# Performance work log

Hardware: AMD Instinct MI355X
Metric: run time of the kernel (lower is better)

The kernel has to match this reference:

```python
import jax, jax.numpy as jnp
from jax import lax

D_MODEL = 2048
BATCH = 4
SEQ = 2048
DEPTH = 4

N_MIXERS = 3
N_ATTN_LAYERS = (DEPTH + 2) // 3
N_RWKV_LAYERS = (DEPTH + 1) // 3
N_CONV_LAYERS = DEPTH // 3
PLE_DIM = 256
NORM_EPS = 1e-6
NEG_INF = -1e30

ATTN_GROUPS = ((128, 1), (512, 4), (2048, 16))
N_GROUPS = 3
ATTN_HEADS = 16
ATTN_HEAD_DIM = D_MODEL // ATTN_HEADS
ATTN_BLOCK = 128

RWKV_HEAD_SIZE = 64
RWKV_HEADS = D_MODEL // RWKV_HEAD_SIZE
RWKV_DECAY_LORA = 96
RWKV_A_LORA = 96
RWKV_GATE_LORA = 256
RWKV_GN_EPS = 6.4e-4

CONV_WIDTH = 3

D_FF = 5632
FFN_CONV_WIDTH = 3


def rms_norm(x, g):
    xf = x.astype(jnp.float32)
    y = xf * lax.rsqrt(jnp.mean(xf * xf, axis=-1, keepdims=True) + NORM_EPS)
    return (y * g.astype(jnp.float32)).astype(x.dtype)


def causal_dwconv(u, w):
    width = w.shape[0]
    s = u.shape[1]
    up = jnp.pad(u, ((0, 0), (width - 1, 0), (0, 0)))
    y = up[:, 0:s] * w[0]
    for j in range(1, width):
        y = y + up[:, j:j + s] * w[j]
    return y


def alibi_slopes():
    n = N_GROUPS * ATTN_HEADS
    idx = jnp.arange(1, n + 1, dtype=jnp.float32)
    return (2.0 ** (-8.0 * idx / n)).reshape(N_GROUPS, ATTN_HEADS)


def dilated_window_attention(q, k, v, window, dilation, slopes):
    b, s, h, e = q.shape
    n_back = window // dilation
    L = s // dilation
    nb = -(-L // ATTN_BLOCK)
    Lp = nb * ATTN_BLOCK

    def to_blocks(t):
        t = t.reshape(b, L, dilation, h, e)
        t = jnp.pad(t, ((0, 0), (0, Lp - L), (0, 0), (0, 0), (0, 0)))
        return t.reshape(b, nb, ATTN_BLOCK, dilation, h, e)

    def with_prev(t):
        prev = jnp.pad(t, ((0, 0), (1, 0), (0, 0), (0, 0), (0, 0), (0, 0)))[:, :-1]
        return jnp.concatenate([prev, t], axis=2)

    qb = to_blocks(q)
    kw = with_prev(to_blocks(k))
    vw = with_prev(to_blocks(v))

    scale = ATTN_HEAD_DIM ** -0.5
    scores = jnp.einsum('bnqrhe,bnkrhe->bnrhqk', qb, kw,
                        preferred_element_type=jnp.float32) * scale
    qi = jnp.arange(ATTN_BLOCK)[:, None]
    kj = jnp.arange(2 * ATTN_BLOCK)[None, :]
    dist = qi + ATTN_BLOCK - kj
    first = (jnp.arange(nb) == 0)[:, None, None]
    valid = (dist >= 0) & (dist <= n_back) & jnp.logical_not(first & (kj < ATTN_BLOCK))
    bias = -(slopes.astype(jnp.float32)[:, None, None] * (dist * dilation).astype(jnp.float32)[None])
    scores = scores + bias[None, None, None]
    scores = jnp.where(valid[None, :, None, None], scores, NEG_INF)
    m = jnp.max(scores, axis=-1, keepdims=True)
    pr = jnp.exp(scores - m)
    denom = jnp.sum(pr, axis=-1, keepdims=True)
    out = jnp.einsum('bnrhqk,bnkrhe->bnqrhe', (pr / denom).astype(v.dtype), vw)
    lse = (m + jnp.log(denom))[..., 0]
    out = out.reshape(b, Lp, dilation, h, e)[:, :L].reshape(b, s, h, e)
    lse = lse.transpose(0, 1, 4, 2, 3).reshape(b, Lp, dilation, h)[:, :L].reshape(b, s, h)
    return out, lse


def attention_mixer(h, w_qkv, w_o, slopes):
    b, s, _ = h.shape
    qkv = (h @ w_qkv).reshape(b, s, N_GROUPS, 3, ATTN_HEADS, ATTN_HEAD_DIM)
    outs, lses = [], []
    for g, (window, dil) in enumerate(ATTN_GROUPS):
        o, l = dilated_window_attention(qkv[:, :, g, 0], qkv[:, :, g, 1], qkv[:, :, g, 2],
                                        window, dil, slopes[g])
        outs.append(o)
        lses.append(l)
    outs = jnp.stack(outs, 0)
    alpha = jax.nn.softmax(jnp.stack(lses, 0), axis=0)
    o = jnp.sum(alpha[..., None].astype(outs.dtype) * outs, axis=0)
    return o.reshape(b, s, ATTN_HEADS * ATTN_HEAD_DIM) @ w_o


def rwkv7_mixer(h, mu, w_rkv, w0, w_w1, w_w2, a0, w_a1, w_a2, w_g1, w_g2,
                k_k, k_a, r_k, ln_g, ln_b, w_o):
    b, s, d = h.shape
    H, N = RWKV_HEADS, RWKV_HEAD_SIZE
    xx = jnp.pad(h, ((0, 0), (1, 0), (0, 0)))[:, :-1] - h
    x_rkv = h[None] + xx[None] * mu[:3, None, None, :]
    xw = h + xx * mu[3]
    xa = h + xx * mu[4]
    xg = h + xx * mu[5]
    rkv = jnp.einsum('nbsd,nde->nbse', x_rkv, w_rkv)
    r, k, v = rkv[0], rkv[1], rkv[2]
    w_log = -jax.nn.softplus(-(w0 + jnp.tanh(xw @ w_w1) @ w_w2)) - 0.5
    a = jax.nn.sigmoid(a0 + (xa @ w_a1) @ w_a2)
    g = jax.nn.sigmoid(xg @ w_g1) @ w_g2

    kk = (k * k_k).reshape(b, s, H, N).astype(jnp.float32)
    kk = kk / jnp.maximum(jnp.sqrt(jnp.sum(kk * kk, axis=-1, keepdims=True)), 1e-12)
    k = k * (1 + (a - 1) * k_a)
    decay = jnp.exp(-jnp.exp(w_log.astype(jnp.float32)))

    rh = r.reshape(b, s, H, N)
    kh = k.reshape(b, s, H, N)
    vh = v.reshape(b, s, H, N)
    ah = a.reshape(b, s, H, N).astype(jnp.float32)

    def tm(t):
        return jnp.moveaxis(t.astype(jnp.float32), 1, 0)

    seq_in = (tm(rh), tm(decay.reshape(b, s, H, N)), tm(kh), tm(vh), tm(-kk), tm(kk * ah))

    def step(state, inp):
        r_t, w_t, k_t, v_t, a_t, b_t = inp
        sa = jnp.einsum('bhvk,bhk->bhv', state, a_t)
        state = (state * w_t[:, :, None, :] + sa[..., None] * b_t[:, :, None, :]
                 + v_t[..., None] * k_t[:, :, None, :])
        y_t = jnp.einsum('bhvk,bhk->bhv', state, r_t)
        return state, y_t

    state0 = jnp.zeros((b, H, N, N), jnp.float32)
    _, y = lax.scan(step, state0, seq_in)
    y = jnp.moveaxis(y, 0, 1)
    mean = jnp.mean(y, axis=-1, keepdims=True)
    var = jnp.mean(jnp.square(y - mean), axis=-1, keepdims=True)
    y = ((y - mean) * lax.rsqrt(var + RWKV_GN_EPS)).reshape(b, s, d)
    y = (y * ln_g.astype(jnp.float32) + ln_b.astype(jnp.float32)).astype(h.dtype)
    bonus = jnp.sum(rh * kh * r_k, axis=-1, keepdims=True) * vh
    y = y + bonus.reshape(b, s, d)
    return (y * g) @ w_o


def short_conv_mixer(h, w_in, conv_w, w_out):
    bcu = h @ w_in
    gate_b, gate_c, u = jnp.split(bcu, 3, axis=-1)
    y = causal_dwconv(gate_c * u, conv_w)
    return (gate_b * y) @ w_out


def conv_ffn(h, w_gu, conv_w, conv_b, w_down):
    gate, up = jnp.split(h @ w_gu, 2, axis=-1)
    gate = causal_dwconv(gate, conv_w) + conv_b
    return (jax.nn.silu(gate) * up) @ w_down


def setup_inputs(seed: int = 0) -> dict:
    key = jax.random.key(seed)
    ks = iter(jax.random.split(key, 64))
    f32 = jnp.float32
    D, F = D_MODEL, D_FF

    def nrm(shape, scale):
        return jax.random.normal(next(ks), shape, f32) * scale

    def gain(shape):
        return 1.0 + nrm(shape, 0.02)

    nA, nB, nC = N_ATTN_LAYERS, N_RWKV_LAYERS, N_CONV_LAYERS
    inp = {}
    inp['x'] = nrm((BATCH, SEQ, D), 1.0)
    inp['p'] = nrm((DEPTH, BATCH, SEQ, PLE_DIM), 1.0)
    inp['attn_norm'] = gain((nA, D))
    inp['attn_w_qkv'] = nrm((nA, D, N_GROUPS * 3 * ATTN_HEADS * ATTN_HEAD_DIM), D ** -0.5)
    inp['attn_w_o'] = nrm((nA, ATTN_HEADS * ATTN_HEAD_DIM, D), (ATTN_HEADS * ATTN_HEAD_DIM) ** -0.5)
    inp['rwkv_norm'] = gain((nB, D))
    inp['rwkv_mu'] = jax.random.uniform(next(ks), (nB, 6, D), f32)
    inp['rwkv_w_rkv'] = nrm((nB, 3, D, D), D ** -0.5)
    inp['rwkv_w0'] = jax.random.uniform(next(ks), (nB, D), f32, -6.0, -1.0)
    inp['rwkv_w_w1'] = nrm((nB, D, RWKV_DECAY_LORA), D ** -0.5)
    inp['rwkv_w_w2'] = nrm((nB, RWKV_DECAY_LORA, D), RWKV_DECAY_LORA ** -0.5)
    inp['rwkv_a0'] = nrm((nB, D), 0.1)
    inp['rwkv_w_a1'] = nrm((nB, D, RWKV_A_LORA), D ** -0.5)
    inp['rwkv_w_a2'] = nrm((nB, RWKV_A_LORA, D), RWKV_A_LORA ** -0.5)
    inp['rwkv_w_g1'] = nrm((nB, D, RWKV_GATE_LORA), D ** -0.5)
    inp['rwkv_w_g2'] = nrm((nB, RWKV_GATE_LORA, D), RWKV_GATE_LORA ** -0.5)
    inp['rwkv_k_k'] = 0.85 + nrm((nB, D), 0.02)
    inp['rwkv_k_a'] = 1.0 + nrm((nB, D), 0.02)
    inp['rwkv_r_k'] = nrm((nB, RWKV_HEADS, RWKV_HEAD_SIZE), 0.1)
    inp['rwkv_ln_g'] = gain((nB, D))
    inp['rwkv_ln_b'] = nrm((nB, D), 0.01)
    inp['rwkv_w_o'] = nrm((nB, D, D), D ** -0.5)
    inp['conv_norm'] = gain((nC, D))
    inp['conv_w_in'] = nrm((nC, D, 3 * D), D ** -0.5)
    inp['conv_w'] = nrm((nC, CONV_WIDTH, D), CONV_WIDTH ** -0.5)
    inp['conv_w_out'] = nrm((nC, D, D), D ** -0.5)
    inp['ffn_norm'] = gain((DEPTH, D))
    inp['ffn_w_gu'] = nrm((DEPTH, D, 2 * F), D ** -0.5)
    inp['ffn_conv_w'] = nrm((DEPTH, FFN_CONV_WIDTH, F), FFN_CONV_WIDTH ** -0.5)
    inp['ffn_conv_b'] = nrm((DEPTH, F), 0.01)
    inp['ffn_w_down'] = nrm((DEPTH, F, D), F ** -0.5)
    inp['ple_w_proj'] = nrm((DEPTH, PLE_DIM, D), PLE_DIM ** -0.5)
    inp['ple_norm'] = gain((DEPTH, D))
    inp['ple_w_gate'] = nrm((DEPTH, D, D), D ** -0.5)
    inp['final_norm'] = gain((D,))
    return inp


def reference(x, p, attn_norm, attn_w_qkv, attn_w_o,
              rwkv_norm, rwkv_mu, rwkv_w_rkv, rwkv_w0, rwkv_w_w1, rwkv_w_w2,
              rwkv_a0, rwkv_w_a1, rwkv_w_a2, rwkv_w_g1, rwkv_w_g2,
              rwkv_k_k, rwkv_k_a, rwkv_r_k, rwkv_ln_g, rwkv_ln_b, rwkv_w_o,
              conv_norm, conv_w_in, conv_w, conv_w_out,
              ffn_norm, ffn_w_gu, ffn_conv_w, ffn_conv_b, ffn_w_down,
              ple_w_proj, ple_norm, ple_w_gate, final_norm):
    slopes = alibi_slopes()
    for i in range(DEPTH):
        kind, j = i % N_MIXERS, i // N_MIXERS
        if kind == 0:
            h = rms_norm(x, attn_norm[j])
            x = x + attention_mixer(h, attn_w_qkv[j], attn_w_o[j], slopes)
        elif kind == 1:
            h = rms_norm(x, rwkv_norm[j])
            x = x + rwkv7_mixer(h, rwkv_mu[j], rwkv_w_rkv[j], rwkv_w0[j], rwkv_w_w1[j], rwkv_w_w2[j],
                                rwkv_a0[j], rwkv_w_a1[j], rwkv_w_a2[j], rwkv_w_g1[j], rwkv_w_g2[j],
                                rwkv_k_k[j], rwkv_k_a[j], rwkv_r_k[j], rwkv_ln_g[j], rwkv_ln_b[j],
                                rwkv_w_o[j])
        else:
            h = rms_norm(x, conv_norm[j])
            x = x + short_conv_mixer(h, conv_w_in[j], conv_w[j], conv_w_out[j])
        h = rms_norm(x, ffn_norm[i])
        x = x + conv_ffn(h, ffn_w_gu[i], ffn_conv_w[i], ffn_conv_b[i], ffn_w_down[i])
        gate = jax.nn.sigmoid(rms_norm(x, ple_norm[i]) @ ple_w_gate[i])
        x = x + gate * (p[i] @ ple_w_proj[i])
    return rms_norm(x, final_norm)
```

## Files before the change

### kernel.hip

```cpp
#include <hip/hip_runtime.h>
#include <cstdio>
#include <cstdint>
__device__ __forceinline__ int fresh_lane() { int l; asm volatile("v_mbcnt_lo_u32_b32 %0, -1, 0\n\tv_mbcnt_hi_u32_b32 %0, -1, %0" : "=v"(l)); return l; }
#ifndef MK_PER_PHASE
#define MK_PER_PHASE 0
#endif
namespace pg8 {
#define PG8_LAS __attribute__((address_space(3)))
typedef unsigned short bf16_t;
typedef short bf16x8 __attribute__((ext_vector_type(8)));
typedef float f32x4 __attribute__((ext_vector_type(4)));
typedef unsigned u32x4 __attribute__((ext_vector_type(4)));
constexpr int BM = 256, BK = 64, HALF = 128, HTB = HALF * BK * 2  , STAGE_BYTES = 8 * HTB, NXCD = 8, WGM = 8;

__host__ __device__ __forceinline__ int lds_byte(int r, int c) { const int st = (r >> 4) * 2 + (c >> 5), rr = r & 15, cc = c & 31, ob = rr * 64 + cc * 2; return st * 1024 + (ob ^ (((ob >> 9) & 1) << 5)); }
__host__ __device__ __forceinline__ void stage_rc(int b, int& R, int& C) { const int st = b / 1024, sb = b % 1024, swz = sb ^ (((sb >> 9) & 1) << 5); R = (st >> 1) * 16 + swz / 64; C = (st & 1) * 32 + (swz % 64) / 2; }
__host__ __device__ __forceinline__ int perm32(int rho) { const int n = rho >> 4, i = rho & 15; return 8 * (i >> 2) + 4 * n + (i & 3); }

struct Unit { int pm, pn; };
struct Gemm { const bf16_t* A; const bf16_t* Bt; int M, N, K; size_t a_stride; int grp, nsplit;
    __device__ __forceinline__ int asel(int pn) const { return pn < nsplit ? pn / grp : pn - nsplit + nsplit / grp; } };

struct StaticOrder {
    int nM, nN, nwg, G, c;
    __host__ __device__ void init(int M, int N, int G_, int c_) { nM = M / BM; nN = N / BM; nwg = nM * nN; G = G_; c = c_; }
    __host__ __device__ bool next(int i, Unit& u) const {
        const long L = (long)i * G + c; if (L >= nwg) return false;
        int wgid = (int)L; { const int q = nwg / NXCD, r = nwg % NXCD, xcd = wgid % NXCD, off = wgid / NXCD; wgid = (xcd < r ? xcd * (q + 1) : r * (q + 1) + (xcd - r) * q) + off; }
        const int nig = WGM * nN, gid = wgid / nig, fm = gid * WGM, gsz = (nM - fm) < WGM ? (nM - fm) : WGM;
        u.pm = fm + ((wgid % nig) % gsz); u.pn = (wgid % nig) / gsz; return true;
    }
    __device__ __forceinline__ void a_ready(const Unit&) const {}
    __device__ __forceinline__ void done(const Unit&) const {}
};

__device__ __forceinline__ unsigned cvt_pk_bf16(float lo, float hi) { unsigned r; asm volatile("v_cvt_pk_bf16_f32 %0, %1, %2" : "=v"(r) : "v"(lo), "v"(hi)); return r; }
typedef float f32x2 __attribute__((ext_vector_type(2)));
typedef unsigned u32x2 __attribute__((ext_vector_type(2)));
constexpr int DM = 2048;
constexpr int NPART = 32;
__device__ __forceinline__ float bf2f(unsigned short b) { return __uint_as_float(((unsigned)b) << 16); }
__device__ __forceinline__ float fast_sigmoid(float z) { return __builtin_amdgcn_rcpf(1.0f + __expf(-z)); }

__device__ __forceinline__ void rows_rstd(const float* ssq, int row0, int fq, float (&rs)[2][4]) {
#pragma unroll
    for (int ai = 0; ai < 2; ++ai)
#pragma unroll
        for (int m = 0; m < 4; ++m) { const f32x4* p = (const f32x4*)(ssq + (size_t)(row0 + ai * HALF + m * 16) * NPART + fq * 8); const f32x4 a = p[0], b = p[1];
            float s = ((a[0] + a[1]) + (a[2] + a[3])) + ((b[0] + b[1]) + (b[2] + b[3])); s += __shfl_xor(s, 16); s += __shfl_xor(s, 32);
            rs[ai][m] = __builtin_amdgcn_rsqf(s * (1.0f / (float)DM) + 1e-6f); }
}

template <bool SCALE> struct EpiScaleBf16 {
    static constexpr bool PERM = true, AFTER_DRAIN = false;
    bf16_t* O; int ldc; const float* ssq; int split_cols; size_t split_stride;
    __device__ __forceinline__ void operator()(const f32x4 (&acc)[2][2][4][2], const Unit& u, int wr, int wc, int fr, int fq) const {
        const int row0 = u.pm * BM + wr * 64 + fr; int colt = u.pn * BM; bf16_t* base = O;
        if (split_cols) { const int t = colt / split_cols; base += (size_t)t * split_stride; colt -= t * split_cols; }
        const int col0 = colt + wc * 32 + 8 * fq;
        float rs[2][4];
        if (SCALE) rows_rstd(ssq, row0, fq, rs);
#pragma unroll
        for (int ai = 0; ai < 2; ++ai)
#pragma unroll
            for (int m = 0; m < 4; ++m) { bf16_t* rowp = base + (size_t)(row0 + ai * HALF + m * 16) * ldc + col0; const float sc = SCALE ? rs[ai][m] : 1.0f;
#pragma unroll
                for (int bj = 0; bj < 2; ++bj) { const f32x4 v0 = acc[ai][bj][m][0] * sc, v1 = acc[ai][bj][m][1] * sc;
                    u32x4 w; w.x = cvt_pk_bf16(v0[0], v0[1]); w.y = cvt_pk_bf16(v0[2], v0[3]); w.z = cvt_pk_bf16(v1[0], v1[1]); w.w = cvt_pk_bf16(v1[2], v1[3]);
                    *(u32x4*)(rowp + bj * HALF) = w; } }
    }
};

#define EPI_STORE_X(v, o) do { *(f32x4*)(X + (o)) = (v); u32x2 w_; w_.x = cvt_pk_bf16((v)[0], (v)[1]); w_.y = cvt_pk_bf16((v)[2], (v)[3]); *(u32x2*)(XB + (o)) = w_; \
        ss += ((v)[0] * (v)[0] + (v)[1] * (v)[1]) + ((v)[2] * (v)[2] + (v)[3] * (v)[3]); } while (0)

struct EpiResid {
    static constexpr bool PERM = false, AFTER_DRAIN = false;
    const float* base; float* X; bf16_t* XB; float* SSQ;
    __device__ __forceinline__ void operator()(const f32x4 (&acc)[2][2][4][2], const Unit& u, int wr, int wc, int fr, int fq) const {
        const int row0 = u.pm * BM + wr * 64 + fr, col0 = u.pn * BM + wc * 32 + 4 * fq;
#pragma unroll
        for (int ai = 0; ai < 2; ++ai)
#pragma unroll
            for (int m = 0; m < 4; ++m) { const int r = row0 + ai * HALF + m * 16; const size_t off = (size_t)r * DM + col0; float ss = 0.f;
#pragma unroll
                for (int bj = 0; bj < 2; ++bj)
// ... 312 lines not shown
        unsigned* bar = b.bar;
        __builtin_amdgcn_s_waitcnt(0);
        unsigned nloc = b.st[0], nx = b.st[1];
        if (nloc == 0u) { xcd_barrier_complete(bar, b.x, nloc, nx); b.st[0] = nloc; b.st[1] = nx; }
        const unsigned old = xb_add(&bar[XB_XSUB(b.x)], 1u);
        const unsigned gen = old / nloc;
        if (old + 1u == (gen + 1u) * nloc) {
            __builtin_amdgcn_fence(__ATOMIC_RELEASE, "agent");
            asm volatile("s_waitcnt vmcnt(0)" ::: "memory");
            const unsigned og = xb_add(&bar[XB_TOP], 1u);
            const unsigned tg = og / nx;
            if (og + 1u == (tg + 1u) * nx) xb_add(&bar[XB_TOPGEN], 1u);
            else XB_SPIN(xb_ld(&bar[XB_TOPGEN]) == tg, bar);
            __builtin_amdgcn_fence(__ATOMIC_ACQUIRE, "agent");
            xb_add(&bar[XB_XGEN(b.x)], 1u);
            asm volatile("s_waitcnt vmcnt(0)" ::: "memory");
        } else {
            XB_SPIN(xb_ld(&bar[XB_XGEN(b.x)]) == gen, bar);
            __builtin_amdgcn_fence(__ATOMIC_ACQUIRE, "agent");
            asm volatile("s_waitcnt vmcnt(0)" ::: "memory");
        }
    }
    __syncthreads();
}


struct Params { const float* in[35]; float* out; unsigned char* wsp; int lo, hi; };
struct Frame {
    LAS unsigned char* lds;
    int tid, lane;
    int wave;
    int vcu, G;
    __device__ __forceinline__ void ids() { lane = fresh_lane(); tid = wave * 64 + lane; }
};
constexpr int PTR_OFF = RING_BYTES + 1024;
__device__ __forceinline__ const float* in_ptr(const Frame& F, int idx) {
    const LAS unsigned* p = (const LAS unsigned*)(F.lds + PTR_OFF) + 2 * idx; const unsigned lo = __builtin_amdgcn_readfirstlane(p[0]), hi = __builtin_amdgcn_readfirstlane(p[1]);
    return (const float*)(const GAS float*)(size_t)(((unsigned long long)hi << 32) | lo); }
#define T_OUT 35
#define T_WS 36
enum { I_X = 0, I_P, I_ATTN_NORM, I_ATTN_WQKV, I_ATTN_WO, I_RWKV_NORM, I_RWKV_MU, I_RWKV_WRKV, I_RWKV_W0, I_RWKV_WW1, I_RWKV_WW2, I_RWKV_A0, I_RWKV_WA1, I_RWKV_WA2, I_RWKV_WG1, I_RWKV_WG2,
       I_RWKV_KK, I_RWKV_KA, I_RWKV_RK, I_RWKV_LNG, I_RWKV_LNB, I_RWKV_WO, I_CONV_NORM, I_CONV_WIN, I_CONV_W, I_CONV_WOUT, I_FFN_NORM, I_FFN_WGU, I_FFN_CONVW, I_FFN_CONVB, I_FFN_WDOWN,
       I_PLE_WPROJ, I_PLE_NORM, I_PLE_WGATE, I_FINAL_NORM };

struct MatI { int in_idx; long long src_off; int gain_idx; int gain_off; long long dst_off; int K, N, Kp, Np; };
#define MAT(ii, so, gi, go, dof, K_, N_, Kp_, Np_) { ii, (long long)(so), gi, go, (long long)(dof), K_, N_, Kp_, Np_ }
__device__ const MatI kMats[] = {
    MAT(I_ATTN_WQKV, 0, I_ATTN_NORM, 0, WS_WQKV, D, NQKV, D, NQKV),
    MAT(I_ATTN_WQKV, (long long)D * NQKV, I_ATTN_NORM, D, WS_WQKV + 72 * MiB, D, NQKV, D, NQKV),
    MAT(I_ATTN_WO, 0, -1, 0, WS_WAO, D, D, D, D),
    MAT(I_ATTN_WO, (long long)D * D, -1, 0, WS_WAO + 8 * MiB, D, D, D, D),
    MAT(I_RWKV_WRKV, 0, -1, 0, WS_WR1, D, D, D, D),
    MAT(I_RWKV_WRKV, (long long)D * D, -1, 0, WS_WR1 + (size_t)2048 * D * 2, D, D, D, D),
    MAT(I_RWKV_WRKV, 2ll * D * D, -1, 0, WS_WR1 + (size_t)4096 * D * 2, D, D, D, D),
    MAT(I_RWKV_WW1, 0, -1, 0, WS_WR1 + (size_t)6144 * D * 2, D, 96, D, 256),
    MAT(I_RWKV_WA1, 0, -1, 0, WS_WR1 + (size_t)6400 * D * 2, D, 96, D, 256),
    MAT(I_RWKV_WG1, 0, -1, 0, WS_WR1 + (size_t)6656 * D * 2, D, 256, D, 256),
    MAT(I_RWKV_WW2, 0, -1, 0, WS_WR2, 96, D, 256, D),
    MAT(I_RWKV_WA2, 0, -1, 0, WS_WR2 + (size_t)2048 * 256 * 2, 96, D, 256, D),
    MAT(I_RWKV_WG2, 0, -1, 0, WS_WR2 + (size_t)4096 * 256 * 2, 256, D, 256, D),
    MAT(I_RWKV_WO, 0, -1, 0, WS_WRO, D, D, D, D),
    MAT(I_CONV_WIN, 0, I_CONV_NORM, 0, WS_WCIN, D, 3 * D, D, 3 * D),
    MAT(I_CONV_WOUT, 0, -1, 0, WS_WCOUT, D, D, D, D),
    MAT(I_FFN_WGU, 0ll * D * 2 * FF, I_FFN_NORM, 0 * D, WS_WGU + 0 * 44 * MiB, D, 2 * FF, D, 2 * FF),
    MAT(I_FFN_WGU, 1ll * D * 2 * FF, I_FFN_NORM, 1 * D, WS_WGU + 1 * 44 * MiB, D, 2 * FF, D, 2 * FF),
    MAT(I_FFN_WGU, 2ll * D * 2 * FF, I_FFN_NORM, 2 * D, WS_WGU + 2 * 44 * MiB, D, 2 * FF, D, 2 * FF),
    MAT(I_FFN_WGU, 3ll * D * 2 * FF, I_FFN_NORM, 3 * D, WS_WGU + 3 * 44 * MiB, D, 2 * FF, D, 2 * FF),
    MAT(I_FFN_WDOWN, 0ll * FF * D, -1, 0, WS_WDN + 0 * 22 * MiB, FF, D, FF, D),
    MAT(I_FFN_WDOWN, 1ll * FF * D, -1, 0, WS_WDN + 1 * 22 * MiB, FF, D, FF, D),
    MAT(I_FFN_WDOWN, 2ll * FF * D, -1, 0, WS_WDN + 2 * 22 * MiB, FF, D, FF, D),
    MAT(I_FFN_WDOWN, 3ll * FF * D, -1, 0, WS_WDN + 3 * 22 * MiB, FF, D, FF, D),
    MAT(I_PLE_WGATE, 0ll * D * D, I_PLE_NORM, 0 * D, WS_WPG + 0 * 8 * MiB, D, D, D, D),
    MAT(I_PLE_WGATE, 1ll * D * D, I_PLE_NORM, 1 * D, WS_WPG + 1 * 8 * MiB, D, D, D, D),
    MAT(I_PLE_WGATE, 2ll * D * D, I_PLE_NORM, 2 * D, WS_WPG + 2 * 8 * MiB, D, D, D, D),
    MAT(I_PLE_WGATE, 3ll * D * D, I_PLE_NORM, 3 * D, WS_WPG + 3 * 8 * MiB, D, D, D, D),
    MAT(I_PLE_WPROJ, 0ll * PLE * D, -1, 0, WS_WPP + 0 * MiB, PLE, D, PLE, D),
    MAT(I_PLE_WPROJ, 1ll * PLE * D, -1, 0, WS_WPP + 1 * MiB, PLE, D, PLE, D),
    MAT(I_PLE_WPROJ, 2ll * PLE * D, -1, 0, WS_WPP + 2 * MiB, PLE, D, PLE, D),
    MAT(I_PLE_WPROJ, 3ll * PLE * D, -1, 0, WS_WPP + 3 * MiB, PLE, D, PLE, D),
};
constexpr int NMAT = sizeof(kMats) / sizeof(kMats[0]);

__device__ __forceinline__ void conv_item(const float* W, const float* gain, int K, int N, int Kp, int Np, bf16* WT, LAS float* scr, int item, int lane) {
    const int nblk = Np / 32, kb = item / nblk, nb = item % nblk, k0 = 64 * kb, n0 = 32 * nb;
    const int n = n0 + (lane & 31);
#pragma unroll 8
    for (int i = 0; i < 32; ++i) { const int kk = 2 * i + (lane >> 5), k = k0 + kk; float v = 0.f;
        if (k < K && n < N) { v = W[(size_t)k * N + n]; if (gain) v *= gain[k]; }
        scr[kk * 33 + (lane & 31)] = v; }
    LDS_WAIT(); asm volatile("" ::: "memory");
    const int c = lane & 7;
#pragma unroll
    for (int j = 0; j < 4; ++j) { const int nn = (lane >> 3) + 8 * j; const LAS float* s = scr + (8 * c) * 33 + nn;
        v4u o; o.x = pk2(s[0 * 33], s[1 * 33]); o.y = pk2(s[2 * 33], s[3 * 33]); o.z = pk2(s[4 * 33], s[5 * 33]); o.w = pk2(s[6 * 33], s[7 * 33]);
        *(GAS v4u*)(WT + (size_t)(n0 + nn) * Kp + k0 + 8 * c) = o; }
    LDS_WAIT(); asm volatile("" ::: "memory");
}

__device__ __forceinline__ void p_prologue(Frame& F) {
    F.ids();
    unsigned char* const ws_ = (unsigned char*)in_ptr(F, T_WS);
    LAS float* scr = (LAS float*)(F.lds + F.wave * 16384);
    const int gw = F.vcu * NWAVES + F.wave, NGW = F.G * NWAVES;
    int it = gw, base = 0;
    for (int mi = 0; mi < NMAT; ++mi) {
        const MatI mt = kMats[mi]; const int cnt = (mt.Kp / 64) * (mt.Np / 32);
        const float* src = in_ptr(F, mt.in_idx) + mt.src_off; const float* gain = mt.gain_idx >= 0 ? in_ptr(F, mt.gain_idx) + mt.gain_off : nullptr; bf16* dst = (bf16*)(ws_ + mt.dst_off);
        while (it < base + cnt) { conv_item(src, gain, mt.K, mt.N, mt.Kp, mt.Np, dst, scr, it - base, F.lane); it += NGW; }
        base += cnt;
    }
    const float* x = in_ptr(F, I_X); bf16* xb = (bf16*)(ws_ + WS_XB); float* ssq = (float*)(ws_ + WS_SSQ);
    for (int m = gw; m < M; m += NGW) {
        const GAS f32x4* xr = (const GAS f32x4*)(x + (size_t)m * D) + F.lane; GAS v2u* o8 = (GAS v2u*)(xb + (size_t)m * D) + F.lane; float s = 0.f;
#pragma unroll
        for (int j = 0; j < 8; ++j) { const f32x4 v = xr[64 * j]; s += (v[0] * v[0] + v[1] * v[1]) + (v[2] * v[2] + v[3] * v[3]); v2u w; w.x = pk2(v[0], v[1]); w.y = pk2(v[2], v[3]); o8[64 * j] = w; }
        s = wave_sum(s);
        if (F.lane < 32) ssq[(size_t)m * 32 + F.lane] = F.lane == 0 ? s : 0.f;
    }
    const GAS f32x4* p4 = (const GAS f32x4*)in_ptr(F, I_P); GAS v2u* pb = (GAS v2u*)(ws_ + WS_PB);
    for (size_t i = (size_t)F.vcu * NTHR + F.tid; i < (size_t)DEPTH * M * PLE / 4; i += (size_t)F.G * NTHR) { const f32x4 v = p4[i]; v2u w; w.x = pk2(v[0], v[1]); w.y = pk2(v[2], v[3]); pb[i] = w; }
}

__device__ __forceinline__ int tokrow(int b, int v, int Lsh) { return b * SEQ + ((v & ((1 << Lsh) - 1)) << (11 - Lsh)) + (v >> Lsh); }
template <int OFF> __device__ __forceinline__ s16x4 tr_read(unsigned a) { s16x4 r; asm volatile("ds_read_b64_tr_b16 %0, %1 offset:%2" : "=&v"(r) : "v"(a), "i"(OFF) : "memory"); return r; }
constexpr int VROW = 320;

template <bool COMBINE>
__device__ __forceinline__ void attn_phase(Frame& F, const bf16* QKV, bf16* O12, float* LSE, bf16* MO) {
    F.ids();
    const unsigned ldsb = (unsigned)(size_t)F.lds;
    const int nunits = COMBINE ? NB * 16 * 8 : NB * 2 * 16 * 8;
    for (int u = F.vcu; u < nunits; u += F.G) {
        F.ids();
        const int lane = F.lane, ql = lane & 31, hh = lane >> 5;
        const int qblk = u & 7, h = (u >> 3) & 15, rest = u >> 7;
        const int gg = COMBINE ? 0 : 1 + (rest & 1), b = COMBINE ? rest : (rest >> 1);
        const int Lsh = gg == 0 ? 11 : (gg == 1 ? 9 : 7);
        const int q0 = qblk * 256, cs0 = (q0 >> Lsh) << Lsh, kv0 = (q0 - 128) > cs0 ? (q0 - 128) : cs0;
        const bf16* Qp = QKV + (size_t)gg * 6144 + h * 128; const bf16* Kp = Qp + 2048; const bf16* Vp = Qp + 4096;
        __syncthreads();
        for (int i = F.tid; i < (q0 + 256 - kv0) * 16; i += NTHR) { const int v = kv0 + (i >> 4), ch = i & 15;
            const v4u val = *(const GAS v4u*)(Vp + (size_t)tokrow(b, v, Lsh) * NQKV + ch * 8);
            *(LAS v4u*)(F.lds + (v - (q0 - 128)) * VROW + ch * 16) = val; }
        __syncthreads();
        const int qw0 = q0 + 32 * F.wave, cs = (qw0 >> Lsh) << Lsh;
        const int qrow = tokrow(b, qw0 + ql, Lsh);
        bf16x8 qf[8];
#pragma unroll
        for (int s = 0; s < 8; ++s) qf[s] = *(const GAS bf16x8*)(Qp + (size_t)qrow * NQKV + 16 * s + 8 * hh);
        f32x16 S[5];
#define LOADK(dst, kb_) do { const int ks_ = qw0 - 128 + 32 * (kb_); if (ks_ >= cs) { const bf16* kp_ = Kp + (size_t)tokrow(b, ks_ + ql, Lsh) * NQKV + 8 * hh; \
        _Pragma("unroll") for (int s_ = 0; s_ < 8; ++s_) dst[s_] = *(const GAS bf16x8*)(kp_ + 16 * s_); } } while (0)
#define QKBLK(kf_, kb_) do { _Pragma("unroll") for (int r_ = 0; r_ < 16; ++r_) S[kb_][r_] = 0.f; \
        if ((qw0 - 128 + 32 * (kb_)) >= cs) { _Pragma("unroll") for (int s_ = 0; s_ < 8; ++s_) S[kb_] = __builtin_amdgcn_mfma_f32_32x32x16_bf16(kf_[s_], qf[s_], S[kb_], 0, 0, 0); } \
        __builtin_amdgcn_sched_barrier(0); } while (0)
        {
            bf16x8 ka[8], kbf[8];
#pragma unroll
            for (int s_ = 0; s_ < 8; ++s_) { ka[s_] = (bf16x8){0, 0, 0, 0, 0, 0, 0, 0}; kbf[s_] = ka[s_]; }
            LOADK(ka, 0); __builtin_amdgcn_sched_barrier(0);
            LOADK(kbf, 1); QKBLK(ka, 0);
            LOADK(ka, 2); QKBLK(kbf, 1);
            LOADK(kbf, 3); QKBLK(ka, 2);
            LOADK(ka, 4); QKBLK(kbf, 3);
            QKBLK(ka, 4);
        }
#undef LOADK
#undef QKBLK
        const float c1 = 0.08838834764831845f * 1.4426950408889634f;
        const float sl2 = exp2f(-8.0f * (float)(gg * 16 + h + 1) / 48.0f) * (float)(1 << (11 - Lsh)) * 1.4426950408889634f;
        const float lb = -sl2 * (float)(ql - 4 * hh);
        float mx = -3.0e38f;
#pragma unroll
        for (int kb = 0; kb < 5; ++kb) { const bool live = (qw0 - 128 + 32 * kb) >= cs;
#pragma unroll
            for (int r = 0; r < 16; ++r) { const int cr = (r & 3) + 8 * (r >> 2);
                float sc = S[kb][r] * c1 + (sl2 * (float)(cr - 128 + 32 * kb) + lb);
                if (kb == 0) sc = (cr + 4 * hh >= ql) ? sc : -1.0e30f;
                if (kb == 4) sc = (cr + 4 * hh <= ql) ? sc : -1.0e30f;
                sc = live ? sc : -1.0e30f;
                S[kb][r] = sc; mx = fmaxf(mx, sc); } }
        mx = fmaxf(mx, __shfl_xor(mx, 32));
        float l = 0.f;
#pragma unroll
        for (int kb = 0; kb < 5; ++kb)
#pragma unroll
            for (int r = 0; r < 16; ++r) { const float p = __builtin_amdgcn_exp2f(S[kb][r] - mx); S[kb][r] = p; l += p; }
        l += __shfl_xor(l, 32);
        f32x16 o[4];
// ... 76 lines not shown
            *(GAS v4u*)(ACT + (size_t)(r0 + k) * FF + c) = pack8(o); }
    }
}
__device__ __forceinline__ void conv_mix_phase(Frame& F, const bf16* BCU, bf16* Z, const float* cw) {
    F.ids();
    constexpr int C8 = D / 8;
    const size_t total = (size_t)(M / 4) * C8;
    for (size_t i = (size_t)F.vcu * NTHR + F.tid; i < total; i += (size_t)F.G * NTHR) {
        const int rg = (int)(i / C8), c8 = (int)(i % C8), r0 = rg * 4, t0 = r0 & (SEQ - 1), c = c8 * 8;
        float w0[8], w1[8], w2[8];
#pragma unroll
        for (int j = 0; j < 8; ++j) { w0[j] = cw[c + j]; w1[j] = cw[D + c + j]; w2[j] = cw[2 * D + c + j]; }
        float cu[6][8];
#pragma unroll
        for (int k = 0; k < 6; ++k) { const int t = t0 - 2 + k;
            if (t >= 0) { float a[8], b2[8]; const bf16* rp = BCU + (size_t)(r0 - 2 + k) * (3 * D) + c; unpack8(*(const GAS v4u*)(rp + D), a); unpack8(*(const GAS v4u*)(rp + 2 * D), b2);
#pragma unroll
                for (int j = 0; j < 8; ++j) cu[k][j] = a[j] * b2[j]; }
            else {
#pragma unroll
                for (int j = 0; j < 8; ++j) cu[k][j] = 0.f; } }
#pragma unroll
        for (int k = 0; k < 4; ++k) { float gb[8], o[8]; unpack8(*(const GAS v4u*)(BCU + (size_t)(r0 + k) * (3 * D) + c), gb);
#pragma unroll
            for (int j = 0; j < 8; ++j) o[j] = gb[j] * (w0[j] * cu[k][j] + w1[j] * cu[k + 1][j] + w2[j] * cu[k + 2][j]);
            *(GAS v4u*)(Z + (size_t)(r0 + k) * D + c) = pack8(o); }
    }
}

__device__ __forceinline__ void rwkv_mix_phase(Frame& F, const float* X, const float* ssq, const float* gn, const float* mu, bf16* MIX) {
    F.ids();
    const int gw = F.vcu * NWAVES + F.wave, NGW = F.G * NWAVES, lane = F.lane;
    for (int m = gw; m < M; m += NGW) {
        const int t = m & (SEQ - 1);
        float s1 = lane < 32 ? ssq[(size_t)m * 32 + lane] : 0.f, s0 = (lane < 32 && t > 0) ? ssq[(size_t)(m - 1) * 32 + lane] : 0.f;
        s1 = wave_sum(s1); s0 = wave_sum(s0);
        const float r1 = __builtin_amdgcn_rsqf(s1 * (1.0f / D) + 1e-6f), r0 = t > 0 ? __builtin_amdgcn_rsqf(s0 * (1.0f / D) + 1e-6f) : 0.f;
        const GAS f32x4* x1 = (const GAS f32x4*)(X + (size_t)m * D) + lane; const GAS f32x4* x0 = (const GAS f32x4*)(X + (size_t)(t > 0 ? m - 1 : m) * D) + lane;
        const GAS f32x4* g4 = (const GAS f32x4*)gn + lane; const GAS f32x4* mu4 = (const GAS f32x4*)mu + lane;
#pragma unroll 2
        for (int j = 0; j < 8; ++j) { const f32x4 gv = g4[64 * j]; const f32x4 hv = x1[64 * j] * gv * r1, hp = x0[64 * j] * gv * r0, xx = hp - hv;
#pragma unroll
            for (int i = 0; i < 6; ++i) { const f32x4 o = hv + xx * mu4[i * (D / 4) + 64 * j]; v2u w; w.x = pk2(o[0], o[1]); w.y = pk2(o[2], o[3]);
                *((GAS v2u*)(MIX + (size_t)i * M * D + (size_t)m * D) + lane + 64 * j) = w; } }
    }
}

constexpr int SC_T = 32, SC_ARR = SC_T * 64 * 4, SC_BUF = 5 * SC_ARR + SC_T * 32 * 4, SC_YOFF = 2 * SC_BUF, SC_YB = SC_T * 32 * 4;
__device__ __forceinline__ void rwkv_scan_phase(Frame& F, const float* RKV, const float* WAG, const float* k_k, const float* k_a, float* Y) {
    F.ids();
    const int tid = F.tid, lane = F.lane, wave = F.wave;
    for (int item = F.vcu; item < NB * 32 * 2; item += F.G) {
        const int half = item & 1, h = (item >> 1) & 31, b = item >> 6;
        const size_t gbase = (size_t)b * SEQ * D + h * 64;
        __syncthreads();
        if (wave >= 4) {
            const int st = tid - 256, ts = st >> 4, c4 = st & 15;
            const f32x4 kkc = *(const GAS f32x4*)(k_k + h * 64 + 4 * c4), kac = *(const GAS f32x4*)(k_a + h * 64 + 4 * c4);
            for (int ci = -1; ci < SEQ / SC_T; ++ci) {
                if (ci >= 1) {
                    const int t = st >> 3, v4 = st & 7; const LAS float* yb = (const LAS float*)(F.lds + SC_YOFF + ((ci - 1) & 1) * SC_YB);
                    *(GAS f32x4*)(Y + gbase + (size_t)((ci - 1) * SC_T + t) * D + 32 * half + 4 * v4) = *(const LAS f32x4*)(yb + t * 32 + 4 * v4);
                }
                if (ci + 1 < SEQ / SC_T) {
                    LAS unsigned char* bp = F.lds + ((ci + 1) & 1) * SC_BUF;
#pragma unroll
                    for (int ps = 0; ps < 2; ++ps) { const int tt = ts + 16 * ps; const size_t go = gbase + (size_t)((ci + 1) * SC_T + tt) * D + 4 * c4;
                        const f32x4 r4 = *(const GAS f32x4*)(RKV + go), k4 = *(const GAS f32x4*)(RKV + (size_t)M * D + go), v4 = *(const GAS f32x4*)(RKV + 2 * (size_t)M * D + go);
                        const f32x4 w4 = *(const GAS f32x4*)(WAG + go), a4 = *(const GAS f32x4*)(WAG + (size_t)M * D + go);
                        const f32x4 kr = k4 * kkc; float n2 = (kr[0] * kr[0] + kr[1] * kr[1]) + (kr[2] * kr[2] + kr[3] * kr[3]); n2 = red16(n2);
                        const float rn = 1.0f / fmaxf(sqrtf(n2), 1e-12f); const f32x4 kk = kr * rn;
                        const f32x4 kn = k4 * (1.0f + (a4 - 1.0f) * kac);
                        const int lo = tt * 64 + 4 * c4;
                        *(LAS f32x4*)(bp + 0 * SC_ARR + lo * 4) = r4; *(LAS f32x4*)(bp + 1 * SC_ARR + lo * 4) = w4; *(LAS f32x4*)(bp + 2 * SC_ARR + lo * 4) = kn;
                        *(LAS f32x4*)(bp + 3 * SC_ARR + lo * 4) = -kk; *(LAS f32x4*)(bp + 4 * SC_ARR + lo * 4) = kk * a4;
                        if ((c4 >> 3) == half) *(LAS f32x4*)(bp + 5 * SC_ARR + (tt * 32 + 4 * (c4 & 7)) * 4) = v4; }
                }
                __syncthreads();
            }
            {   const int ci = SEQ / SC_T; const int t = st >> 3, v4 = st & 7; const LAS float* yb = (const LAS float*)(F.lds + SC_YOFF + ((ci - 1) & 1) * SC_YB);
                *(GAS f32x4*)(Y + gbase + (size_t)((ci - 1) * SC_T + t) * D + 32 * half + 4 * v4) = *(const LAS f32x4*)(yb + t * 32 + 4 * v4); }
        } else {
            const int row = lane >> 3, kg = lane & 7, vr = 8 * wave + row;
            float s[8];
#pragma unroll
            for (int i = 0; i < 8; ++i) s[i] = 0.f;
            __syncthreads();
            for (int ci = 0; ci < SEQ / SC_T; ++ci) {
                const LAS unsigned char* bp = F.lds + (ci & 1) * SC_BUF; LAS float* yb = (LAS float*)(F.lds + SC_YOFF + (ci & 1) * SC_YB);
#pragma unroll 4
                for (int t = 0; t < SC_T; ++t) {
                    const int lo = (t * 64 + 8 * kg) * 4;
                    const f32x4 ra = *(const LAS f32x4*)(bp + 0 * SC_ARR + lo), rb = *(const LAS f32x4*)(bp + 0 * SC_ARR + lo + 16);
                    const f32x4 wa = *(const LAS f32x4*)(bp + 1 * SC_ARR + lo), wb = *(const LAS f32x4*)(bp + 1 * SC_ARR + lo + 16);
                    const f32x4 ka = *(const LAS f32x4*)(bp + 2 * SC_ARR + lo), kb = *(const LAS f32x4*)(bp + 2 * SC_ARR + lo + 16);
                    const f32x4 aa = *(const LAS f32x4*)(bp + 3 * SC_ARR + lo), ab = *(const LAS f32x4*)(bp + 3 * SC_ARR + lo + 16);
                    const f32x4 ba = *(const LAS f32x4*)(bp + 4 * SC_ARR + lo), bb = *(const LAS f32x4*)(bp + 4 * SC_ARR + lo + 16);
                    const float vv = *(const LAS float*)(bp + 5 * SC_ARR + (t * 32 + vr) * 4);
                    float sa = ((s[0] * aa[0] + s[1] * aa[1]) + (s[2] * aa[2] + s[3] * aa[3])) + ((s[4] * ab[0] + s[5] * ab[1]) + (s[6] * ab[2] + s[7] * ab[3]));
                    sa = red8(sa);
#pragma unroll
                    for (int i = 0; i < 4; ++i) { s[i] = s[i] * wa[i] + (sa * ba[i] + vv * ka[i]); s[4 + i] = s[4 + i] * wb[i] + (sa * bb[i] + vv * kb[i]); }
                    float y = ((s[0] * ra[0] + s[1] * ra[1]) + (s[2] * ra[2] + s[3] * ra[3])) + ((s[4] * rb[0] + s[5] * rb[1]) + (s[6] * rb[2] + s[7] * rb[3]));
                    y = red8(y);
                    if (kg == 0) yb[t * 32 + vr] = y;
                }
                __syncthreads();
            }
        }
    }
    __syncthreads();
}

__device__ __forceinline__ void rwkv_post_phase(Frame& F, const float* Y, const float* RKV, const float* WAG, const float* k_a, const float* r_k, const float* ln_g, const float* ln_b, bf16* MO) {
    F.ids();
    const int gw = F.vcu * NWAVES + F.wave, NGW = F.G * NWAVES, lane = F.lane;
    for (int it = gw; it < M * 32; it += NGW) {
        const int row = it >> 5, h = it & 31, c = h * 64 + lane; const size_t o = (size_t)row * D + c;
        const float y = Y[o], r = RKV[o], k = RKV[(size_t)M * D + o], v = RKV[2 * (size_t)M * D + o], a = WAG[(size_t)M * D + o], g = WAG[2 * (size_t)M * D + o];
        const float mean = wave_sum(y) * (1.0f / 64.0f), dy = y - mean, var = wave_sum(dy * dy) * (1.0f / 64.0f);
        const float yn = dy * __builtin_amdgcn_rsqf(var + 6.4e-4f) * ln_g[c] + ln_b[c];
        const float kn = k * (1.0f + (a - 1.0f) * k_a[c]);
        const float bonus = wave_sum(r * kn * r_k[c]) * v;
        MO[o] = (bf16)f2bf((yn + bonus) * g);
    }
}

__device__ __forceinline__ void final_norm_phase(Frame& F, float* X, const float* gn) {
    F.ids();
    const int gw = F.vcu * NWAVES + F.wave, NGW = F.G * NWAVES, lane = F.lane;
    for (int m = gw; m < M; m += NGW) {
        GAS f32x4* xr = (GAS f32x4*)(X + (size_t)m * D) + lane; const GAS f32x4* g4 = (const GAS f32x4*)gn + lane;
        f32x4 v[8]; float s = 0.f;
#pragma unroll
        for (int j = 0; j < 8; ++j) { v[j] = xr[64 * j]; s += (v[j][0] * v[j][0] + v[j][1] * v[j][1]) + (v[j][2] * v[j][2] + v[j][3] * v[j][3]); }
        const float rs = __builtin_amdgcn_rsqf(wave_sum(s) * (1.0f / D) + 1e-6f);
#pragma unroll
        for (int j = 0; j < 8; ++j) xr[64 * j] = v[j] * rs * g4[64 * j];
    }
}

constexpr int NPH = 43;
__host__ __device__ constexpr bool phase_used(int ph) {
    if (ph < 2 || ph == NPH - 1) return true;
    const int L = (ph - 2) / 10, s = (ph - 2) % 10, kind = L % 3;
    if (s >= 6) return true;
    return kind == 0 ? s < 4 : (kind == 1 ? true : s < 3);
}

#define IN(k) (lo <= (k) && (k) < hi)
#if MK_PER_PHASE
#define SEAM(k) do { } while (0)
#else
#define SEAM(k) do { if ((k) + 1 < hi) { XcdBarrier b_; b_.bar = (unsigned*)(ws + WS_CTL) + CW_BAR; b_.x = xb_xcc_id(); b_.st = (volatile LAS unsigned*)(F.lds + MISC_OFF) + 8; xcd_barrier(b_); } } while (0)
#endif
#define ws ((unsigned char*)in_ptr(F, T_WS))
#define XO ((float*)in_ptr(F, T_OUT))
#define INP(i) in_ptr(F, (i))
#define MO ((bf16*)(ws + WS_MO))
#define scr (ws + WS_SCR)
template <int L> __device__ __forceinline__ void layer_phases(Frame& F, const int lo, const int hi, const XcdBarrier& bar, const int bid) {
    constexpr int pb = 2 + 10 * L, kind = L % 3, j = L / 3, ver = 3 * L;
#define xcur ((L == 0) ? INP(I_X) : (const float*)XO)
#define XB0 ((bf16*)(ws + WS_XB))
#define SQ0 ((float*)(ws + WS_SSQ))
#define XBV(v) (XB0 + (size_t)((v) & 1) * M * D)
#define SQV(v) (SQ0 + (size_t)((v) & 1) * M * 32)
#define Wout ((const bf16*)(ws + (kind == 0 ? WS_WAO + (size_t)j * 8 * MiB : (kind == 1 ? WS_WRO : WS_WCOUT))))
    if constexpr (kind == 0) {
#define QKV ((bf16*)(scr + SC_QKV))
#define O12 ((bf16*)(scr + SC_O12))
#define LSE ((float*)(scr + SC_LSE))
        if (IN(pb + 0)) {
            pg8::Gemm g{XBV(ver), (const bf16*)(ws + WS_WQKV + (size_t)j * 72 * MiB), M, NQKV, D, 0, 1 << 30, 1 << 30};
            pg8::StaticOrder S; S.init(M, NQKV, F.G, bid);
            pg8::EpiScaleBf16<true> E{QKV, NQKV, SQV(ver), 0, 0};
            pg8::gemm_phase<pg8::EpiScaleBf16<true>, pg8::StaticOrder, true, true>(F.lds, g, S, E, F.wave);
            SEAM(pb + 0);
        }
        if (IN(pb + 1)) { attn_phase<false>(F, QKV, O12, LSE, MO); SEAM(pb + 1); }
        if (IN(pb + 2)) { attn_phase<true>(F, QKV, O12, LSE, MO); SEAM(pb + 2); }
    } else if constexpr (kind == 1) {
#define MIX ((bf16*)(scr + SC_MIX))
#define WAG ((float*)(scr + SC_WAG))
#define RKV ((float*)(scr + SC_RKV))
#define T1 ((bf16*)(scr + SC_T1))
#define YB ((float*)(scr + SC_Y))
        if (IN(pb + 0)) { rwkv_mix_phase(F, xcur, SQV(ver), INP(I_RWKV_NORM) + (size_t)j * D, INP(I_RWKV_MU) + (size_t)j * 6 * D, MIX); SEAM(pb + 0); }
        if (IN(pb + 1)) {
// ... 54 lines not shown
        pg8::EpiPle E{SQV(ver + 2), XO, (const bf16*)(ws + WS_PPO) + (size_t)L * M * D, XO, XBV(ver + 3), SQV(ver + 3)};
        pg8::gemm_phase<pg8::EpiPle, pg8::StaticOrder, true, true>(F.lds, g, S, E, F.wave);
        SEAM(pb + 9);
    }
}

__global__ void __launch_bounds__(NTHR, 2) mega_fwd(Params P) {
    extern __shared__ __attribute__((aligned(16))) unsigned char lds_raw[];
    Frame F;
    F.lds = (LAS unsigned char*)lds_raw;
    F.wave = __builtin_amdgcn_readfirstlane((int)threadIdx.x >> 6); F.ids();
    F.G = gridDim.x; { const int bx = blockIdx.x; F.vcu = (F.G % 8 == 0) ? (bx % 8) * (F.G / 8) + bx / 8 : bx; }
    volatile LAS unsigned* MISC = (volatile LAS unsigned*)(F.lds + MISC_OFF);
    for (int u = F.tid; u < (LDS_BYTES - RING_BYTES) / 4; u += NTHR) ((LAS unsigned*)(F.lds + RING_BYTES))[u] = 0u;
    __syncthreads();
    if (F.tid == 0) {
#pragma unroll
        for (int i = 0; i < 35; ++i) ((LAS unsigned long long*)(F.lds + PTR_OFF))[i] = (unsigned long long)(size_t)P.in[i];
        ((LAS unsigned long long*)(F.lds + PTR_OFF))[T_OUT] = (unsigned long long)(size_t)P.out; ((LAS unsigned long long*)(F.lds + PTR_OFF))[T_WS] = (unsigned long long)(size_t)P.wsp; }
    __syncthreads();
    XcdBarrier bar; bar.bar = nullptr; bar.x = 0; bar.st = nullptr;
#if !MK_PER_PHASE
    (void)xcd_barrier_post((unsigned*)(P.wsp + WS_CTL) + CW_BAR, MISC + 8);
#endif
    const int lo = P.lo, hi = P.hi;
    const int bid = (int)blockIdx.x;

    if (IN(0)) { p_prologue(F); SEAM(0); }
    if (IN(1)) {
        pg8::Gemm g{(const bf16*)(ws + WS_PB), (const bf16*)(ws + WS_WPP), M, 4 * D, PLE, (size_t)M * PLE * 2, 8, 1 << 30};
        pg8::StaticOrder S; S.init(M, 4 * D, F.G, bid);
        pg8::EpiScaleBf16<false> E{(bf16*)(ws + WS_PPO), D, nullptr, D, (size_t)M * D};
        pg8::gemm_phase<pg8::EpiScaleBf16<false>, pg8::StaticOrder, true, true>(F.lds, g, S, E, F.wave);
        SEAM(1);
    }
    layer_phases<0>(F, lo, hi, bar, bid);
    layer_phases<1>(F, lo, hi, bar, bid);
    layer_phases<2>(F, lo, hi, bar, bid);
    layer_phases<3>(F, lo, hi, bar, bid);
    if (IN(NPH - 1)) final_norm_phase(F, XO, INP(I_FINAL_NORM));
#undef IN
#undef SEAM
#undef ws
#undef XO
#undef INP
#undef MO
#undef scr
#undef xcur
#undef XB0
#undef SQ0
#undef Wout
#undef QKV
#undef O12
#undef LSE
#undef MIX
#undef WAG
#undef RKV
#undef T1
#undef YB
#undef BCU
#undef GU
#undef ACT
#undef XBV
#undef SQV
}

extern "C" void kernel_launch(void* const* d_in, const int* in_sizes, int n_in, void* d_out, int out_size, void* d_ws, size_t ws_size, hipStream_t stream) {
    static int grid = 0;
    if (grid == 0) {
        if (n_in != 35 || out_size != M * D || ws_size < WS_END) { fprintf(stderr, "kernel_launch: unexpected problem: n_in %d out %d ws %zu (need %zu)\n", n_in, out_size, ws_size, (size_t)WS_END); grid = -1; return; }
        int dev = 0, cus = 0, per_cu = 0;
        if (hipGetDevice(&dev) != hipSuccess || hipDeviceGetAttribute(&cus, hipDeviceAttributeMultiprocessorCount, dev) != hipSuccess) { grid = -1; return; }
        if (hipFuncSetAttribute((const void*)mega_fwd, hipFuncAttributeMaxDynamicSharedMemorySize, LDS_BYTES) != hipSuccess) { fprintf(stderr, "kernel_launch: hipFuncSetAttribute failed\n"); grid = -1; return; }
        if (hipOccupancyMaxActiveBlocksPerMultiprocessor(&per_cu, (const void*)mega_fwd, NTHR, LDS_BYTES) != hipSuccess || per_cu < 1) fprintf(stderr, "kernel_launch: occupancy query says %d blocks per CU\n", per_cu);
        (void)hipGetLastError();
        grid = cus;
    }
    if (grid < 0) return;
    if (hipMemsetAsync((char*)d_ws + WS_CTL, 0, CTL_ZERO_BYTES, stream) != hipSuccess) return;
    Params a{};
    for (int i = 0; i < 35; ++i) a.in[i] = (const float*)d_in[i];
    a.out = (float*)d_out; a.wsp = (unsigned char*)d_ws;
#if MK_PER_PHASE
    for (int ph = 0; ph < NPH; ++ph) { if (!phase_used(ph)) continue; a.lo = ph; a.hi = ph + 1; hipLaunchKernelGGL(mega_fwd, dim3(grid), dim3(NTHR), LDS_BYTES, stream, a); }
#else
    a.lo = 0; a.hi = NPH; hipLaunchKernelGGL(mega_fwd, dim3(grid), dim3(NTHR), LDS_BYTES, stream, a);
#endif
}
```

Before: 6.991 ms.

## Vectorize weight-conversion loads and software-pipeline RWKV scan with packed math

The weight conversion prologue now loads 64x64 tiles with 128-bit global loads into registers, applies the gain there, and transposes through LDS in two halves. This replaces scalar strided loads. The RWKV sequential scan loop is rewritten to double-buffer its LDS operand loads across timesteps and to use float2 vectors, which can map to packed FMA. A probe macro for repeating phases is also added, but it is disabled by default. The risks are higher register pressure and changed FMA association order in the scan.

```diff
diff --git a/kernel.hip b/kernel.hip
--- a/kernel.hip
+++ b/kernel.hip
@@ -2,6 +2,11 @@
 #include <cstdio>
 #include <cstdint>
 __device__ __forceinline__ int fresh_lane() { int l; asm volatile("v_mbcnt_lo_u32_b32 %0, -1, 0\n\tv_mbcnt_hi_u32_b32 %0, -1, %0" : "=v"(l)); return l; }
+#ifndef PROBE_PH
+#define PROBE_PH -1
+#define PROBE_PH2 -1
+#define PROBE_REPS 0
+#endif
 #ifndef MK_PER_PHASE
 #define MK_PER_PHASE 0
 #endif
@@ -480,19 +485,29 @@
 constexpr int NMAT = sizeof(kMats) / sizeof(kMats[0]);
 
 __device__ __forceinline__ void conv_item(const float* W, const float* gain, int K, int N, int Kp, int Np, bf16* WT, LAS float* scr, int item, int lane) {
-    const int nblk = Np / 32, kb = item / nblk, nb = item % nblk, k0 = 64 * kb, n0 = 32 * nb;
-    const int n = n0 + (lane & 31);
-#pragma unroll 8
-    for (int i = 0; i < 32; ++i) { const int kk = 2 * i + (lane >> 5), k = k0 + kk; float v = 0.f;
-        if (k < K && n < N) { v = W[(size_t)k * N + n]; if (gain) v *= gain[k]; }
-        scr[kk * 33 + (lane & 31)] = v; }
-    LDS_WAIT(); asm volatile("" ::: "memory");
+    const int nblk = Np / 64, kb = item / nblk, nb = item % nblk, k0 = 64 * kb, n0 = 64 * nb;
+    const int kr = lane >> 3, n4 = lane & 7;
+    f32x4 v[2][8];
+#pragma unroll
+    for (int hf = 0; hf < 2; ++hf)
+#pragma unroll
+        for (int i = 0; i < 8; ++i) { const int k = k0 + 8 * i + kr, n = n0 + 32 * hf + 4 * n4;
+            v[hf][i] = (k < K && n < N) ? *(const GAS f32x4*)(W + (size_t)k * N + n) : (f32x4){0.f, 0.f, 0.f, 0.f}; }
+    if (gain) {
+#pragma unroll
+        for (int i = 0; i < 8; ++i) { const int k = k0 + 8 * i + kr; const float g = k < K ? gain[k] : 0.f; v[0][i] *= g; v[1][i] *= g; } }
     const int c = lane & 7;
 #pragma unroll
-    for (int j = 0; j < 4; ++j) { const int nn = (lane >> 3) + 8 * j; const LAS float* s = scr + (8 * c) * 33 + nn;
-        v4u o; o.x = pk2(s[0 * 33], s[1 * 33]); o.y = pk2(s[2 * 33], s[3 * 33]); o.z = pk2(s[4 * 33], s[5 * 33]); o.w = pk2(s[6 * 33], s[7 * 33]);
-        *(GAS v4u*)(WT + (size_t)(n0 + nn) * Kp + k0 + 8 * c) = o; }
-    LDS_WAIT(); asm volatile("" ::: "memory");
+    for (int hf = 0; hf < 2; ++hf) {
+#pragma unroll
+        for (int i = 0; i < 8; ++i) { LAS float* d = scr + (8 * i + kr) * 33 + 4 * n4; d[0] = v[hf][i][0]; d[1] = v[hf][i][1]; d[2] = v[hf][i][2]; d[3] = v[hf][i][3]; }
+        LDS_WAIT(); asm volatile("" ::: "memory");
+#pragma unroll
+        for (int j = 0; j < 4; ++j) { const int nn = (lane >> 3) + 8 * j; const LAS float* sp = scr + (8 * c) * 33 + nn;
+            v4u o; o.x = pk2(sp[0 * 33], sp[1 * 33]); o.y = pk2(sp[2 * 33], sp[3 * 33]); o.z = pk2(sp[4 * 33], sp[5 * 33]); o.w = pk2(sp[6 * 33], sp[7 * 33]);
+            *(GAS v4u*)(WT + (size_t)(n0 + 32 * hf + nn) * Kp + k0 + 8 * c) = o; }
+        LDS_WAIT(); asm volatile("" ::: "memory");
+    }
 }
 
 __device__ __forceinline__ void p_prologue(Frame& F) {
@@ -502,7 +517,7 @@
     const int gw = F.vcu * NWAVES + F.wave, NGW = F.G * NWAVES;
     int it = gw, base = 0;
     for (int mi = 0; mi < NMAT; ++mi) {
-        const MatI mt = kMats[mi]; const int cnt = (mt.Kp / 64) * (mt.Np / 32);
+        const MatI mt = kMats[mi]; const int cnt = (mt.Kp / 64) * (mt.Np / 64);
         const float* src = in_ptr(F, mt.in_idx) + mt.src_off; const float* gain = mt.gain_idx >= 0 ? in_ptr(F, mt.gain_idx) + mt.gain_off : nullptr; bf16* dst = (bf16*)(ws_ + mt.dst_off);
         while (it < base + cnt) { conv_item(src, gain, mt.K, mt.N, mt.Kp, mt.Np, dst, scr, it - base, F.lane); it += NGW; }
         base += cnt;
@@ -745,29 +760,46 @@
                 *(GAS f32x4*)(Y + gbase + (size_t)((ci - 1) * SC_T + t) * D + 32 * half + 4 * v4) = *(const LAS f32x4*)(yb + t * 32 + 4 * v4); }
         } else {
             const int row = lane >> 3, kg = lane & 7, vr = 8 * wave + row;
-            float s[8];
-#pragma unroll
-            for (int i = 0; i < 8; ++i) s[i] = 0.f;
+            typedef float f32x2 __attribute__((ext_vector_type(2)));
+            f32x2 s[4];
+#pragma unroll
+            for (int i = 0; i < 4; ++i) s[i] = (f32x2){0.f, 0.f};
             __syncthreads();
             for (int ci = 0; ci < SEQ / SC_T; ++ci) {
                 const LAS unsigned char* bp = F.lds + (ci & 1) * SC_BUF; LAS float* yb = (LAS float*)(F.lds + SC_YOFF + (ci & 1) * SC_YB);
-#pragma unroll 4
-                for (int t = 0; t < SC_T; ++t) {
-                    const int lo = (t * 64 + 8 * kg) * 4;
-                    const f32x4 ra = *(const LAS f32x4*)(bp + 0 * SC_ARR + lo), rb = *(const LAS f32x4*)(bp + 0 * SC_ARR + lo + 16);
-                    const f32x4 wa = *(const LAS f32x4*)(bp + 1 * SC_ARR + lo), wb = *(const LAS f32x4*)(bp + 1 * SC_ARR + lo + 16);
-                    const f32x4 ka = *(const LAS f32x4*)(bp + 2 * SC_ARR + lo), kb = *(const LAS f32x4*)(bp + 2 * SC_ARR + lo + 16);
-                    const f32x4 aa = *(const LAS f32x4*)(bp + 3 * SC_ARR + lo), ab = *(const LAS f32x4*)(bp + 3 * SC_ARR + lo + 16);
-                    const f32x4 ba = *(const LAS f32x4*)(bp + 4 * SC_ARR + lo), bb = *(const LAS f32x4*)(bp + 4 * SC_ARR + lo + 16);
-                    const float vv = *(const LAS float*)(bp + 5 * SC_ARR + (t * 32 + vr) * 4);
-                    float sa = ((s[0] * aa[0] + s[1] * aa[1]) + (s[2] * aa[2] + s[3] * aa[3])) + ((s[4] * ab[0] + s[5] * ab[1]) + (s[6] * ab[2] + s[7] * ab[3]));
-                    sa = red8(sa);
-#pragma unroll
-                    for (int i = 0; i < 4; ++i) { s[i] = s[i] * wa[i] + (sa * ba[i] + vv * ka[i]); s[4 + i] = s[4 + i] * wb[i] + (sa * bb[i] + vv * kb[i]); }
-                    float y = ((s[0] * ra[0] + s[1] * ra[1]) + (s[2] * ra[2] + s[3] * ra[3])) + ((s[4] * rb[0] + s[5] * rb[1]) + (s[6] * rb[2] + s[7] * rb[3]));
-                    y = red8(y);
-                    if (kg == 0) yb[t * 32 + vr] = y;
+#define SC_LOAD(R_, W_, K_, A_, B_, V_, t_) do { const int lo_ = ((t_) * 64 + 8 * kg) * 4; \
+                    const f32x4 ra_ = *(const LAS f32x4*)(bp + 0 * SC_ARR + lo_), rb_ = *(const LAS f32x4*)(bp + 0 * SC_ARR + lo_ + 16); \
+                    const f32x4 wa_ = *(const LAS f32x4*)(bp + 1 * SC_ARR + lo_), wb_ = *(const LAS f32x4*)(bp + 1 * SC_ARR + lo_ + 16); \
+                    const f32x4 ka_ = *(const LAS f32x4*)(bp + 2 * SC_ARR + lo_), kb_ = *(const LAS f32x4*)(bp + 2 * SC_ARR + lo_ + 16); \
+                    const f32x4 aa_ = *(const LAS f32x4*)(bp + 3 * SC_ARR + lo_), ab_ = *(const LAS f32x4*)(bp + 3 * SC_ARR + lo_ + 16); \
+                    const f32x4 ba_ = *(const LAS f32x4*)(bp + 4 * SC_ARR + lo_), bb_ = *(const LAS f32x4*)(bp + 4 * SC_ARR + lo_ + 16); \
+                    V_ = *(const LAS float*)(bp + 5 * SC_ARR + ((t_) * 32 + vr) * 4); \
+                    R_[0] = (f32x2){ra_[0], ra_[1]}; R_[1] = (f32x2){ra_[2], ra_[3]}; R_[2] = (f32x2){rb_[0], rb_[1]}; R_[3] = (f32x2){rb_[2], rb_[3]}; \
+                    W_[0] = (f32x2){wa_[0], wa_[1]}; W_[1] = (f32x2){wa_[2], wa_[3]}; W_[2] = (f32x2){wb_[0], wb_[1]}; W_[3] = (f32x2){wb_[2], wb_[3]}; \
+                    K_[0] = (f32x2){ka_[0], ka_[1]}; K_[1] = (f32x2){ka_[2], ka_[3]}; K_[2] = (f32x2){kb_[0], kb_[1]}; K_[3] = (f32x2){kb_[2], kb_[3]}; \
+                    A_[0] = (f32x2){aa_[0], aa_[1]}; A_[1] = (f32x2){aa_[2], aa_[3]}; A_[2] = (f32x2){ab_[0], ab_[1]}; A_[3] = (f32x2){ab_[2], ab_[3]}; \
+                    B_[0] = (f32x2){ba_[0], ba_[1]}; B_[1] = (f32x2){ba_[2], ba_[3]}; B_[2] = (f32x2){bb_[0], bb_[1]}; B_[3] = (f32x2){bb_[2], bb_[3]}; } while (0)
+#define SC_STEP(R_, W_, K_, A_, B_, V_, t_) do { \
+                    f32x2 q0_ = s[0] * A_[0], q1_ = s[1] * A_[1]; q0_ = s[2] * A_[2] + q0_; q1_ = s[3] * A_[3] + q1_; q0_ = q0_ + q1_; \
+                    float sa_ = red8(q0_[0] + q0_[1]); \
+                    const f32x2 vv_ = (f32x2){V_, V_}; \
+                    f32x2 p0_ = s[0] * W_[0] + vv_ * K_[0], p1_ = s[1] * W_[1] + vv_ * K_[1], p2_ = s[2] * W_[2] + vv_ * K_[2], p3_ = s[3] * W_[3] + vv_ * K_[3]; \
+                    const f32x2 sv_ = (f32x2){sa_, sa_}; \
+                    s[0] = sv_ * B_[0] + p0_; s[1] = sv_ * B_[1] + p1_; s[2] = sv_ * B_[2] + p2_; s[3] = sv_ * B_[3] + p3_; \
+                    f32x2 y0_ = s[0] * R_[0], y1_ = s[1] * R_[1]; y0_ = s[2] * R_[2] + y0_; y1_ = s[3] * R_[3] + y1_; y0_ = y0_ + y1_; \
+                    const float y_ = red8(y0_[0] + y0_[1]); \
+                    if (kg == 0) yb[(t_) * 32 + vr] = y_; } while (0)
+                f32x2 r0[4], w0[4], k0[4], a0[4], b0[4], r1[4], w1[4], k1[4], a1[4], b1[4]; float v0, v1;
+                SC_LOAD(r0, w0, k0, a0, b0, v0, 0);
+#pragma unroll
+                for (int t = 0; t < SC_T; t += 2) {
+                    SC_LOAD(r1, w1, k1, a1, b1, v1, t + 1);
+                    SC_STEP(r0, w0, k0, a0, b0, v0, t);
+                    if (t + 2 < SC_T) SC_LOAD(r0, w0, k0, a0, b0, v0, t + 2);
+                    SC_STEP(r1, w1, k1, a1, b1, v1, t + 1);
                 }
+#undef SC_LOAD
+#undef SC_STEP
                 __syncthreads();
             }
         }
@@ -988,7 +1020,8 @@
     for (int i = 0; i < 35; ++i) a.in[i] = (const float*)d_in[i];
     a.out = (float*)d_out; a.wsp = (unsigned char*)d_ws;
 #if MK_PER_PHASE
-    for (int ph = 0; ph < NPH; ++ph) { if (!phase_used(ph)) continue; a.lo = ph; a.hi = ph + 1; hipLaunchKernelGGL(mega_fwd, dim3(grid), dim3(NTHR), LDS_BYTES, stream, a); }
+    for (int ph = 0; ph < NPH; ++ph) { if (!phase_used(ph)) continue; a.lo = ph; a.hi = ph + 1;
+        for (int rep = 0; rep < ((ph == PROBE_PH || ph == PROBE_PH2) ? 1 + PROBE_REPS : 1); ++rep) hipLaunchKernelGGL(mega_fwd, dim3(grid), dim3(NTHR), LDS_BYTES, stream, a); }
 #else
     a.lo = 0; a.hi = NPH; hipLaunchKernelGGL(mega_fwd, dim3(grid), dim3(NTHR), LDS_BYTES, stream, a);
 #endif
```

New measurement: 6.095 ms. 1.15x faster.
